# Optimization experiments

Measured on AMD Instinct MI355X. Metric: run time of the kernel, lower is better.

Reference implementation:

```python
"""One inference step (prompt group + sample group) of a 2-layer interleaved hybrid decoder.

Layer i uses token mixer (i mod 2): even layers use a short gated convolution mixer
(LFM2 / Hymba style), odd layers use a multi-scale causal pooling mixer (PoolFormer
style). Each mixer branch is widened Mamba-style: its single combined input projection
also yields a SiLU gate path of the branch width E that multiplies the branch output
before the output projection. There is no separate channel mixer. Each layer is
x <- x + Mixer_i(RMSNorm(x)), followed by one final RMSNorm.

Conv mixer  : [B, C, h, z] = W_in xn ; y = W_out( silu(z) * B * dwconv3_causal(C * h) )
Pool mixer  : [u, z] = W_in xn ; for channel group g with window w_g in (2,4,8,16):
              p_g = mean(u_g over trailing window w_g, clipped at the sequence start) - u_g ;
              q_g = p_g @ W_g ; y = W_out( silu(z) * scale * q )

Inputs:
  x_prompt     (BATCH, SEQ, D_MODEL)            new sequences, positions 0..SEQ-1
  x_sample     (DEC_BATCH, DEC_SEQ, D_MODEL)     new tokens at positions PAST_LEN..PAST_LEN+DEC_SEQ-1
  state_conv   (N_CONV_LAYERS, DEC_BATCH, CONV_WIDTH-1, EXPAND_WIDTH)   last 2 rows of C*h
  state_pool   (N_POOL_LAYERS, DEC_BATCH, POOL_HIST, EXPAND_WIDTH)      last 15 rows of u
  weights (see setup_inputs)
Outputs (tuple):
  y_prompt          (BATCH, SEQ, D_MODEL)
  y_sample          (DEC_BATCH, DEC_SEQ, D_MODEL)
  new_conv_prompt   (N_CONV_LAYERS, BATCH, CONV_WIDTH-1, EXPAND_WIDTH)
  new_conv_sample   (N_CONV_LAYERS, DEC_BATCH, CONV_WIDTH-1, EXPAND_WIDTH)
  new_pool_prompt   (N_POOL_LAYERS, BATCH, POOL_HIST, EXPAND_WIDTH)
  new_pool_sample   (N_POOL_LAYERS, DEC_BATCH, POOL_HIST, EXPAND_WIDTH)
"""
import jax, jax.numpy as jnp
from jax import lax

D_MODEL = 1024
BATCH = 8
SEQ = 2048
DEPTH = 2
DEC_BATCH = 128
DEC_SEQ = 4
PAST_LEN = 16384

EXPAND = 2
EXPAND_WIDTH = EXPAND * D_MODEL
CONV_WIDTH = 3
POOL_WINDOWS = (2, 4, 8, 16)
N_POOL_GROUPS = len(POOL_WINDOWS)
POOL_GROUP_WIDTH = EXPAND_WIDTH // N_POOL_GROUPS
POOL_HIST = max(POOL_WINDOWS) - 1
N_MIXERS = 2
N_CONV_LAYERS = (DEPTH + 1) // 2
N_POOL_LAYERS = DEPTH // 2
RMS_EPS = 1e-6


def rmsnorm(x, g):
    xf = x.astype(jnp.float32)
    r = lax.rsqrt(jnp.mean(xf * xf, axis=-1, keepdims=True) + RMS_EPS)
    return (xf * r * g.astype(jnp.float32)).astype(x.dtype)


def conv_mixer(h, hist, w_in, conv_w, conv_b, w_out):
    T = h.shape[1]
    proj = h @ w_in
    gb, gc, v, z = jnp.split(proj, 4, axis=-1)
    cv = gc * v
    full = jnp.concatenate([hist.astype(cv.dtype), cv], axis=1)
    conv = conv_b
    for k in range(CONV_WIDTH):
        conv = conv + full[:, k:k + T] * conv_w[k]
    y = gb * conv * jax.nn.silu(z)
    out = y @ w_out
    new_hist = full[:, -(CONV_WIDTH - 1):]
    return out, new_hist


def pool_mixer(h, hist, start_pos, w_in, w_grp, scale, w_out):
    b, T, _ = h.shape
    proj = h @ w_in
    u, z = jnp.split(proj, 2, axis=-1)
    full = jnp.concatenate([hist.astype(u.dtype), u], axis=1)
    fullf = full.astype(jnp.float32)
    cs = jnp.concatenate([jnp.zeros((b, 1, EXPAND_WIDTH), jnp.float32),
                          jnp.cumsum(fullf, axis=1)], axis=1)
    P = POOL_HIST
    pos = (start_pos + jnp.arange(T)).astype(jnp.float32)
    diffs = []
    for g, w in enumerate(POOL_WINDOWS):
        sl = slice(g * POOL_GROUP_WIDTH, (g + 1) * POOL_GROUP_WIDTH)
        win = cs[:, P + 1:P + 1 + T, sl] - cs[:, P + 1 - w:P + 1 - w + T, sl]
        cnt = jnp.minimum(jnp.float32(w), pos + 1.0)
        diffs.append(win / cnt[None, :, None] - fullf[:, P:, sl])
    pooled = jnp.stack(diffs, axis=2).astype(u.dtype)
    mixed = jnp.einsum('btgc,gcd->btgd', pooled, w_grp).reshape(b, T, EXPAND_WIDTH)
    y = mixed * scale * jax.nn.silu(z)
    out = y @ w_out
    new_hist = full[:, -P:]
    return out, new_hist


def _stack(lst, b, rows):
    if lst:
        return jnp.stack(lst)
    return jnp.zeros((0, b, rows, EXPAND_WIDTH), jnp.float32)


def trunk(x, conv_hist, pool_hist, start_pos, norm_g, final_norm_g,
          conv_w_in, conv_w, conv_b, conv_w_out,
          pool_w_in, pool_w_grp, pool_scale, pool_w_out):
    b = x.shape[0]
    new_conv, new_pool = [], []
    ia, ib = 0, 0
    for i in range(DEPTH):
        hn = rmsnorm(x, norm_g[i])
        if i % N_MIXERS == 0:
            out, nh = conv_mixer(hn, conv_hist[ia], conv_w_in[ia], conv_w[ia],
                                 conv_b[ia], conv_w_out[ia])
            new_conv.append(nh)
            ia += 1
        else:
            out, nh = pool_mixer(hn, pool_hist[ib], start_pos, pool_w_in[ib],
                                 pool_w_grp[ib], pool_scale[ib], pool_w_out[ib])
            new_pool.append(nh)
            ib += 1
        x = x + out
    return (rmsnorm(x, final_norm_g), _stack(new_conv, b, CONV_WIDTH - 1),
            _stack(new_pool, b, POOL_HIST))


def setup_inputs(seed: int = 0) -> dict:
    key = jax.random.key(seed)
    ks = jax.random.split(key, 14)
    D, E, Gc = D_MODEL, EXPAND_WIDTH, POOL_GROUP_WIDTH
    nrm = jax.random.normal
    return {
        "x_prompt": nrm(ks[0], (BATCH, SEQ, D), jnp.float32),
        "x_sample": nrm(ks[1], (DEC_BATCH, DEC_SEQ, D), jnp.float32),
        "state_conv": nrm(ks[2], (N_CONV_LAYERS, DEC_BATCH, CONV_WIDTH - 1, E), jnp.float32),
        "state_pool": nrm(ks[3], (N_POOL_LAYERS, DEC_BATCH, POOL_HIST, E), jnp.float32),
        "norm_g": 1.0 + 0.02 * nrm(ks[4], (DEPTH, D), jnp.float32),
        "final_norm_g": 1.0 + 0.02 * nrm(ks[5], (D,), jnp.float32),
        "conv_w_in": nrm(ks[6], (N_CONV_LAYERS, D, 4 * E), jnp.float32) * D ** -0.5,
        "conv_w": nrm(ks[7], (N_CONV_LAYERS, CONV_WIDTH, E), jnp.float32) * CONV_WIDTH ** -0.5,
        "conv_b": 0.02 * nrm(ks[8], (N_CONV_LAYERS, E), jnp.float32),
        "conv_w_out": nrm(ks[9], (N_CONV_LAYERS, E, D), jnp.float32) * E ** -0.5,
        "pool_w_in": nrm(ks[10], (N_POOL_LAYERS, D, 2 * E), jnp.float32) * D ** -0.5,
        "pool_w_grp": nrm(ks[11], (N_POOL_LAYERS, N_POOL_GROUPS, Gc, Gc), jnp.float32) * Gc ** -0.5,
        "pool_scale": 1.0 + 0.02 * nrm(ks[12], (N_POOL_LAYERS, E), jnp.float32),
        "pool_w_out": nrm(ks[13], (N_POOL_LAYERS, E, D), jnp.float32) * E ** -0.5,
    }


def reference(x_prompt, x_sample, state_conv, state_pool, norm_g, final_norm_g,
              conv_w_in, conv_w, conv_b, conv_w_out,
              pool_w_in, pool_w_grp, pool_scale, pool_w_out):
    b = x_prompt.shape[0]
    conv_hist0 = jnp.zeros((N_CONV_LAYERS, b, CONV_WIDTH - 1, EXPAND_WIDTH), x_prompt.dtype)
    pool_hist0 = jnp.zeros((N_POOL_LAYERS, b, POOL_HIST, EXPAND_WIDTH), x_prompt.dtype)
    y_prompt, new_conv_prompt, new_pool_prompt = trunk(
        x_prompt, conv_hist0, pool_hist0, 0, norm_g, final_norm_g,
        conv_w_in, conv_w, conv_b, conv_w_out,
        pool_w_in, pool_w_grp, pool_scale, pool_w_out)
    y_sample, new_conv_sample, new_pool_sample = trunk(
        x_sample, state_conv, state_pool, PAST_LEN, norm_g, final_norm_g,
        conv_w_in, conv_w, conv_b, conv_w_out,
        pool_w_in, pool_w_grp, pool_scale, pool_w_out)
    return (y_prompt, y_sample, new_conv_prompt, new_conv_sample,
            new_pool_prompt, new_pool_sample)
```

## Files before the change

kernel.hip:

```cpp
#include <hip/hip_runtime.h>
#include <cstdio>
#include <cstdint>

#define LAS __attribute__((address_space(3)))
#define GAS __attribute__((address_space(1)))
typedef unsigned short bf16_t;
typedef short bf16x8 __attribute__((ext_vector_type(8)));
typedef float f32x4 __attribute__((ext_vector_type(4)));
typedef unsigned u32x4 __attribute__((ext_vector_type(4)));
typedef unsigned u32x2 __attribute__((ext_vector_type(2)));

constexpr int D = 1024, E = 2048, NB = 8, SEQ = 2048, DB = 128, DSEQ = 4;
constexpr int MP = NB * SEQ, MS = DB * DSEQ, M = MP + MS;
constexpr int N1 = 4 * E, N3 = 2 * E, GC = 512, PH = 15;
constexpr float EPS = 1e-6f;
constexpr size_t O_Y = 0, O_NCP = (size_t)M * D, O_NCS = O_NCP + (size_t)NB * 2 * E, O_NPP = O_NCS + (size_t)DB * 2 * E, O_NPS = O_NPP + (size_t)NB * PH * E;
constexpr size_t MiB = 1u << 20;
constexpr size_t WS_CTL = 0, WS_W4T = 1 * MiB, WS_W5T = 3 * MiB, WS_RS0 = 7 * MiB, WS_W3T = 8 * MiB, WS_XB = 16 * MiB, WS_SS1 = 49 * MiB;
constexpr size_t WS_HV = 53 * MiB, WS_PV = 69 * MiB;
constexpr size_t WS_B = 86 * MiB;
constexpr size_t WS_W1T = 152 * MiB;
constexpr size_t WS_HCV = 168 * MiB, WS_PGB = 171 * MiB, WS_PCV = 174 * MiB, WS_SCV = 177 * MiB, WS_SGB = 181 * MiB;
constexpr size_t WS_WUB = 185 * MiB;
constexpr size_t WS_W3U = 189 * MiB;
// ... 398 lines not shown
          for (int i = 0; i < 4; ++i) { r[i] = r0[i]; r[4 + i] = r1[i]; } }
        u32x4 szp[8];
#pragma unroll
        for (int i = 0; i < 8; ++i) {
            const f32x4 z0 = acc[i >> 2][1][i & 3][0] * r[i], z1 = acc[i >> 2][1][i & 3][1] * r[i];
            float sz[8];
#pragma unroll
            for (int j = 0; j < 4; ++j) { sz[j] = z0[j] * sigm(z0[j]); sz[4 + j] = z1[j] * sigm(z1[j]); }
            szp[i] = f32_to_bf8(sz);
        }
        f32x4 ua[8], ub[8];
#pragma unroll
        for (int i = 0; i < 8; ++i) { ua[i] = acc[i >> 2][0][i & 3][0] * r[i]; ub[i] = acc[i >> 2][0][i & 3][1] * r[i]; }
        if (u.pm >= MP / 256) {
            const int s0 = t0 - MP;
#pragma unroll
            for (int i = 0; i < 8; ++i) { float* o = SV + (size_t)(s0 + i) * E + e0; *(f32x4*)o = ua[i]; *(f32x4*)(o + 4) = ub[i]; *(u32x4*)(SSZ + (size_t)(s0 + i) * E + e0) = szp[i]; }
            return;
        }
        const int run = 2 * u.pm + wr;
        if (fr < 2) {
#pragma unroll
            for (int i = 0; i < 8; ++i) { const size_t o = ((size_t)run * 16 + fr * 8 + i) * E + e0; *(f32x4*)(PV + o) = ua[i]; *(f32x4*)(PV + o + 4) = ub[i]; *(u32x4*)(PSZ + o) = szp[i]; }
        }
        if (fr >= 14) {
#pragma unroll
            for (int i = 0; i < 8; ++i) { const int idx = fr * 8 + i - (128 - PH);
                if (idx >= 0) { float* o = HV + ((size_t)run * PH + idx) * E + e0; *(f32x4*)o = ua[i]; *(f32x4*)(o + 4) = ub[i]; } }
        }
        float pp[8][8];
        const int grp = u.pn >> 2;
#pragma unroll
        for (int c = 0; c < 8; ++c) {
            float x[8], p[8];
#pragma unroll
            for (int i = 0; i < 8; ++i) x[i] = c < 4 ? ua[i][c & 3] : ub[i][c & 3];
            if (grp == 0) pool_lane<2>(x, p); else if (grp == 1) pool_lane<4>(x, p); else if (grp == 2) pool_lane<8>(x, p); else pool_lane<16>(x, p);
#pragma unroll
            for (int i = 0; i < 8; ++i) pp[i][c] = p[i];
        }
        const rsrc_t y1r = mk_rsrc(Y1, (unsigned)((size_t)M * E * 2));
        if (fr >= 2) {
#pragma unroll
            for (int i = 0; i < 8; ++i) { float f[8]; bf8_to_f32(szp[i], f);
#pragma unroll
                for (int c = 0; c < 8; ++c) f[c] *= pp[i][c];
                st16_wt(y1r, (unsigned)(((size_t)(t0 + i) * E + e0) * 2), f32_to_bf8(f)); }
        }
    }
};
struct EpiWp {
    bf16_t* W3T;
    __device__ __forceinline__ void operator()(const f32x4 (&acc)[2][2][4][2], const Unit& u, int wr, int wc, int fr, int fq) const {
#pragma unroll
        for (int ai = 0; ai < 2; ++ai)
#pragma unroll
            for (int m = 0; m < 4; ++m) {
// ... 18 lines not shown
                if (GATHER) { const int b = wr * 4 + m; row = b * SEQ + (SEQ - 16) + fr; ok = fr >= 1; dst = out + O_NPP + ((size_t)b * PH + (fr >= 1 ? fr - 1 : 0)) * E; }
                else { row = u.pm * 256 + ai * 128 + wr * 64 + m * 16 + fr; const int rsn = row - MP; dst = out + O_NPS + ((size_t)(rsn >> 2) * PH + (PH - DSEQ) + (rsn & 3)) * E; }
                const f32x4* sp = (const f32x4*)(ssp1 + (size_t)row * 16);
                const f32x4 st = (sp[0] + sp[1]) + (sp[2] + sp[3]);
                const float r = rsqrtf(((st[0] + st[1]) + (st[2] + st[3])) * (1.0f / D) + EPS);
                if (ok) {
#pragma unroll
                    for (int bj = 0; bj < 2; ++bj) { *(f32x4*)(dst + col0 + bj * 128) = acc[ai][bj][m][0] * r; *(f32x4*)(dst + col0 + bj * 128 + 4) = acc[ai][bj][m][1] * r; } }
            }
    }
};
struct EpiHist {
    float* HP;
    __device__ __forceinline__ void operator()(const f32x4 (&acc)[2][2][4][2], const Unit& u, int wr, int wc, int fr, int fq) const {
        const int col0 = u.pn * 256 + wc * 32 + fq * 8;
#pragma unroll
        for (int ai = 0; ai < 2; ++ai)
#pragma unroll
            for (int m = 0; m < 4; ++m) { float* rowp = HP + (size_t)(u.pm * 256 + ai * 128 + wr * 64 + m * 16 + fr) * E + col0;
#pragma unroll
                for (int bj = 0; bj < 2; ++bj) { *(f32x4*)(rowp + bj * 128) = acc[ai][bj][m][0]; *(f32x4*)(rowp + bj * 128 + 4) = acc[ai][bj][m][1]; } }
    }
};

#define XB_TMO      128
#define XB_XCNT(j)  (256  + 64 * (j))
#define XB_XSUB(j)  (1280 + 64 * (j))
#define XB_XGEN(j)  (2304 + 64 * (j))
#define XB_TOP      3328
#define XB_TOPGEN   3392
#define XCD_BAR_WORDS 3456
#define XB_SPIN_CAP (1u << 18)
__device__ __forceinline__ unsigned xb_ld(unsigned* p)              { return __hip_atomic_load(p, __ATOMIC_RELAXED, __HIP_MEMORY_SCOPE_AGENT); }
__device__ __forceinline__ unsigned xb_add(unsigned* p, unsigned v) { return __hip_atomic_fetch_add(p, v, __ATOMIC_RELAXED, __HIP_MEMORY_SCOPE_AGENT); }
__device__ __forceinline__ unsigned xb_xcc_id() { return (unsigned)__builtin_amdgcn_s_getreg((3 << 11) | 20) & 0xFu; }
#define XB_SPIN(cond, bar) do { unsigned _sp = 0; while (cond) { __builtin_amdgcn_s_sleep(1); \
// ... 81 lines not shown
            const float* src = (a < 3 ? conv_w + (size_t)a * E : conv_b) + u.pn * 64 + c4;
            __builtin_amdgcn_global_load_lds((const unsigned*)src, (LAS unsigned*)(t + 1024), 16, 0, 0); }
    }
};
struct SchedG2 {
    int c; unsigned* cnt2;
    __device__ __forceinline__ bool next(int i, Unit& u) const { u.slot = i & 1; if (i == 0) { prompt_unit(c, 4, u); return true; } if (i == 1 && c < 8) { u.pm = 64 + (c >> 2); u.pn = c & 3; return true; } return false; }
    __device__ __forceinline__ void a_ready(const Unit&) const {}
    __device__ __forceinline__ void done(const Unit& u, int) const {
        asm volatile("s_waitcnt vmcnt(0)" ::: "memory"); __builtin_amdgcn_s_barrier();
        if (threadIdx.x == 0) __hip_atomic_fetch_add(cnt2 + 64 * u.pm, 1u, __ATOMIC_RELAXED, __HIP_MEMORY_SCOPE_AGENT); }
};
struct SchedG3 {
    int c; const unsigned* cnt2; const float* ss1; LAS unsigned char* rsb;
    __device__ __forceinline__ bool next(int i, Unit& u) const {
        if (c >= 8) {
            if (i < 4) { u.pm = 8 * (c & 7) + ((c >> 3) & 7); u.pn = 4 * (c >> 6) + i; u.slot = i ? 2 : 0; return true; }
            if (i == 4 && c - 8 < 48) { const int k = c - 8; if (k < 16) { u.pm = 8 * (k & 7); u.pn = 2 + (k >> 3); } else { u.pm = 64 + ((k - 16) >> 4); u.pn = (k - 16) & 15; } u.slot = 1; return true; }
            return false;
        }
        if (i < 2) { u.pm = 8 * c; u.pn = i; u.slot = i ? 2 : 0; return true; }
        return false;
    }
    __device__ __forceinline__ void a_ready(const Unit& u) const {
        if (u.slot & 2) return;
        wait_count(cnt2 + 64 * u.pm, 4u);
        const int t = threadIdx.x;
        if (t < 256) { const f32x4* sp = (const f32x4*)(ss1 + ((size_t)u.pm * 256 + t) * 16);
            const f32x4 st = (sp[0] + sp[1]) + (sp[2] + sp[3]);
            *(LAS float*)(rsb + (u.slot & 1) * 1024 + t * 4) = rsqrtf(((st[0] + st[1]) + (st[2] + st[3])) * (1.0f / D) + EPS); }
    }
    __device__ __forceinline__ void done(const Unit&, int) const {}
};
struct SchedOne {
    int pm, pn; bool has;
    __device__ __forceinline__ bool next(int i, Unit& u) const { u.slot = 0; if (has && i == 0) { u.pm = pm; u.pn = pn; return true; } return false; }
    __device__ __forceinline__ void a_ready(const Unit&) const {}
    __device__ __forceinline__ void done(const Unit&, int) const {}
// ... 15 lines not shown
#pragma unroll
    for (int i = 0; i < W - 1; ++i) s += x[i];
#pragma unroll
    for (int t = 0; t < NT; ++t) {
        s += x[W - 1 + t];
        const float inv = 1.0f / (float)((zero_hist && t + 1 < W) ? t + 1 : W);
        const f32x4 c = x[W - 1 + t];
        u32x2 o; o.x = cvt_pk_bf16((s[0] * inv - c[0]) * bflo(zw[t].x), (s[1] * inv - c[1]) * bfhi(zw[t].x)); o.y = cvt_pk_bf16((s[2] * inv - c[2]) * bflo(zw[t].y), (s[3] * inv - c[3]) * bfhi(zw[t].y));
        *(u32x2*)(y1 + (size_t)t * E) = o;
        s -= x[t];
    }
}
template <int W> __device__ __forceinline__ void pool_slide_smp(const float* hist, const float* cur, const bf16_t* sz, rsrc_t y1r, unsigned y1off) {
    f32x4 xa[W - 1 + DSEQ], xb[W - 1 + DSEQ]; u32x4 zw[DSEQ];
#pragma unroll
    for (int i = 0; i < W - 1; ++i) { const float* hp = hist + (size_t)(PH - (W - 1) + i) * E; xa[i] = *(const f32x4*)hp; xb[i] = *(const f32x4*)(hp + 4); }
#pragma unroll
    for (int t = 0; t < DSEQ; ++t) { xa[W - 1 + t] = *(const f32x4*)(cur + (size_t)t * E); xb[W - 1 + t] = *(const f32x4*)(cur + (size_t)t * E + 4); zw[t] = *(const u32x4*)(sz + (size_t)t * E); }
    f32x4 sa = (f32x4){0.f, 0.f, 0.f, 0.f}, sb = (f32x4){0.f, 0.f, 0.f, 0.f};
#pragma unroll
    for (int i = 0; i < W - 1; ++i) { sa += xa[i]; sb += xb[i]; }
    constexpr float inv = 1.0f / (float)W;
#pragma unroll
    for (int t = 0; t < DSEQ; ++t) {
        sa += xa[W - 1 + t]; sb += xb[W - 1 + t];
        const f32x4 ca = xa[W - 1 + t], cb = xb[W - 1 + t];
        u32x4 o;
        o.x = cvt_pk_bf16((sa[0] * inv - ca[0]) * bflo(zw[t].x), (sa[1] * inv - ca[1]) * bfhi(zw[t].x)); o.y = cvt_pk_bf16((sa[2] * inv - ca[2]) * bflo(zw[t].y), (sa[3] * inv - ca[3]) * bfhi(zw[t].y));
        o.z = cvt_pk_bf16((sb[0] * inv - cb[0]) * bflo(zw[t].z), (sb[1] * inv - cb[1]) * bfhi(zw[t].z)); o.w = cvt_pk_bf16((sb[2] * inv - cb[2]) * bflo(zw[t].w), (sb[3] * inv - cb[3]) * bfhi(zw[t].w));
        st16_wt(y1r, y1off + (unsigned)(t * E * 2), o);
        sa -= xa[t]; sb -= xb[t];
// ... 92 lines not shown
        LAS float* scr = (LAS float*)(lds + wave * 16384);
        constexpr int IT = (D / 64) * (E / 32);
        const int tw = (bx - 96) * 8 + wave, NTW = (G - 96) * 8;
        { constexpr int I4 = (GC / 64) * (GC / 32);
          for (int it = tw; it < 4 * I4; it += NTW) { const int g = it / I4; p0_transpose_item<true>(w_grp + (size_t)g * GC * GC, GC, GC, nullptr, W4T, g * GC, 2, scr, it % I4, lane); }
          const rsrc_t ur = mk_rsrc(WUB, (unsigned)((size_t)D * E * 2));
          for (int it = tw; it < D * 2; it += NTW) { const int k = it >> 1, hf = it & 1; const float sc = norm_g[D + k]; const float* src = w_in2 + (size_t)k * N3 + hf * 1024;
              f32x4 va[2], vb[2];
#pragma unroll
              for (int j = 0; j < 2; ++j) { va[j] = __builtin_nontemporal_load((const f32x4*)(src + (64 * j + lane) * 8)); vb[j] = __builtin_nontemporal_load((const f32x4*)(src + (64 * j + lane) * 8 + 4)); }
#pragma unroll
              for (int j = 0; j < 2; ++j) { u32x4 o; o.x = cvt_pk_bf16(va[j][0] * sc, va[j][1] * sc); o.y = cvt_pk_bf16(va[j][2] * sc, va[j][3] * sc); o.z = cvt_pk_bf16(vb[j][0] * sc, vb[j][1] * sc); o.w = cvt_pk_bf16(vb[j][2] * sc, vb[j][3] * sc);
                  st16_wt(ur, (unsigned)(((size_t)k * E + hf * 1024 + (64 * j + lane) * 8) * 2), o); } }
          asm volatile("s_waitcnt vmcnt(0)" ::: "memory"); __syncthreads();
          if (tid == 0) __hip_atomic_fetch_add(cntW, 1u, __ATOMIC_RELAXED, __HIP_MEMORY_SCOPE_AGENT); }
        for (int it = tw; it < 3 * IT; it += NTW) {
            const int r = it & (IT - 1), kb = r >> 6, nb = r & 63;
            if (it < IT) p0_transpose_item(w_out1, E, D, nullptr, W2T, 0, 2, scr, r, lane);
            else if (it < 2 * IT) p0_transpose_item(w_in2, D, N3, norm_g + D, W3T, 0, 1, scr, kb * (N3 / 32) + 64 + nb, lane);
            else p0_transpose_item(w_in2, D, N3, norm_g + D, W3U, 0, 2, scr, kb * (N3 / 32) + nb, lane);
        }
        for (int it = tw; it < 2048 * 2; it += NTW) {
            const int row = it >> 1, hf = it & 1;
            if (row < DB * PH) CVT_HALF_ROW(st_pool + (size_t)row * E + hf * 1024, SPB + (size_t)row * E + hf * 1024, 1.0f);
            else {
#pragma unroll
                for (int j = 0; j < 4; ++j) *(u32x2*)(SPB + (size_t)row * E + hf * 1024 + (64 * j + lane) * 4) = (u32x2){0u, 0u}; }
        }
    }
    GRID_SYNC();
    {
        PHASE_IDS(); (void)gw;
        Unit u; prompt_unit(bx, 4, u);
        const int c = tid & 255, e = c * 8, run = 2 * u.pm + (tid >> 8);
        float w0[8], w1[8], w2[8], bb[8];
#pragma unroll
        for (int j = 0; j < 8; ++j) { w0[j] = conv_w[e + j]; w1[j] = conv_w[E + e + j]; w2[j] = conv_w[2 * E + e + j]; bb[j] = conv_b[e + j]; }
        float h0[8], h1[8], g0[8], g1[8], c0[8], c1[8];
        if (run & 15) { const float* h = HCV + ((size_t)(run - 1) * 2) * E + e;
// ... 4 lines not shown
            for (int j = 0; j < 8; ++j) { h0[j] = 0.f; h1[j] = 0.f; } }
        const float* pg = PGB + ((size_t)run * 2) * E + e; const float* pc = PCV + ((size_t)run * 2) * E + e;
#pragma unroll
        for (int j = 0; j < 8; ++j) { g0[j] = pg[j]; g1[j] = pg[E + j]; c0[j] = pc[j]; c1[j] = pc[E + j]; }
        float y0[8], y1[8];
#pragma unroll
        for (int j = 0; j < 8; ++j) { y0[j] = g0[j] * (bb[j] + w0[j] * h0[j] + w1[j] * h1[j] + w2[j] * c0[j]); y1[j] = g1[j] * (bb[j] + w0[j] * h1[j] + w1[j] * c0[j] + w2[j] * c1[j]); }
        *(u32x4*)(BB + ((size_t)run * 128) * E + e) = f32_to_bf8(y0); *(u32x4*)(BB + ((size_t)run * 128 + 1) * E + e) = f32_to_bf8(y1);
        asm volatile("s_waitcnt vmcnt(0)" ::: "memory"); __syncthreads();
    }
    {
        pg8::Gemm g{BB, W2T, M, D, E, E, 0, 0, E, 0, 0}; SchedG2 S{bx, cnt2};
        EpiRes<true> Ep{XB, ss1};
        pg8::gemm_phase<EpiRes<true>, SchedG2, true, true, 0>(lds, g, S, Ep);
    }
    {
        pg8::Gemm g{XB, W3T, M, N3, D, D, 0, 0, D, 0, 0}; SchedG3 S{bx, cnt2, ss1, lds + pg8::STAGE_BYTES + 1024};
        Epi3 Ep{lds + pg8::STAGE_BYTES + 1024, BB, HV, PV, PSZ, SV, SSZ};
        pg8::gemm_phase<Epi3, SchedG3, true, true, 1>(lds, g, S, Ep);
    }
    if (bx >= 64 && bx < 128) {
        const int idx = bx - 64;
        pg8::Gemm g{SPB, W4T, 2048, E, GC, E, 1, GC, GC, 0, 0}; SchedOne S{idx >> 3, idx & 7, true};
        EpiHist Ep{HP};
        pg8::gemm_phase<EpiHist, SchedOne, true, true, 0>(lds, g, S, Ep);
    } else if (bx >= 128 && bx < 144) {
        const int idx = bx - 128, pm = 64 + (idx >> 3);
        wait_count(cnt2 + 64 * pm, 4u);
        pg8::Gemm g{XB, W3U, M, E, D, D, 0, 0, D, 0, 0}; SchedOne S{pm, idx & 7, true};
        EpiU<false> Ep{ss1, out};
        pg8::gemm_phase<EpiU<false>, SchedOne, true, true, 0>(lds, g, S, Ep);
    } else if (bx < 8) {
        if (threadIdx.x < 64) { const int t = threadIdx.x; unsigned sp = 0;
            for (;;) { const bool rdy = t >= NB || __hip_atomic_load(cnt2 + 64 * (8 * (t < NB ? t : 0) + 7), __ATOMIC_RELAXED, __HIP_MEMORY_SCOPE_AGENT) >= 4u;
                if (__all(rdy)) break; __builtin_amdgcn_s_sleep(2); if (++sp > (1u << 21)) break; }
            __builtin_amdgcn_fence(__ATOMIC_ACQUIRE, "agent"); asm volatile("s_waitcnt vmcnt(0)" ::: "memory"); }
        __syncthreads();
        pg8::Gemm g{XB, W3U, M, E, D, D, 0, 0, D, 0, 0}; SchedOne S{0, bx, true};
        EpiU<true> Ep{ss1, out};
        pg8::gemm_phase<EpiU<true>, SchedOne, true, true, 2>(lds, g, S, Ep);
    } else if (bx >= 152) {
        { PHASE_IDS(); LAS float* scr = (LAS float*)(lds + wave * 16384);
          for (int it = (bx - 152) * 8 + wave; it < (E / 64) * (D / 32); it += (G - 152) * 8) p0_transpose_item(w_out2, E, D, p_scale, W5T, 0, 2, scr, it, lane); }
        const int tt = (bx - 152) * 512 + threadIdx.x, NTT = (G - 152) * 512;
        for (int i = tt; i < DB * (PH - DSEQ) * (E / 4); i += NTT) {
            const int b = i / ((PH - DSEQ) * (E / 4)), rem = i % ((PH - DSEQ) * (E / 4)), r = rem / (E / 4), c4 = rem % (E / 4);
            *(f32x4*)(out + O_NPS + ((size_t)b * PH + r) * E + c4 * 4) = *(const f32x4*)(st_pool + ((size_t)b * PH + DSEQ + r) * E + c4 * 4);
        }
    }
    GRID_SYNC();
    unsigned* cntS = cnt5 + 64 * 70;
    { PHASE_IDS(); (void)gw;
        Unit u; prompt_unit(bx, 4, u);
        if (tid < 128) { const int item = bx * 128 + tid, b = item >> 8, c8 = item & 255, es = c8 * 8, ws2 = c8 >> 6;
            const float* hp = HP + ((size_t)b * PH) * E + es; const float* cp = SV + ((size_t)b * DSEQ) * E + es; const bf16_t* zp = SSZ + ((size_t)b * DSEQ) * E + es;
            const rsrc_t yr = mk_rsrc(BB + (size_t)MP * E, (unsigned)((size_t)MS * E * 2)); const unsigned yo = (unsigned)((((size_t)b * DSEQ) * E + es) * 2);
            if (ws2 == 0) pool_slide_smp<2>(hp, cp, zp, yr, yo); else if (ws2 == 1) pool_slide_smp<4>(hp, cp, zp, yr, yo);
            else if (ws2 == 2) pool_slide_smp<8>(hp, cp, zp, yr, yo); else pool_slide_smp<16>(hp, cp, zp, yr, yo);
            count_in(cntS + 64 * (bx >> 5), lane); }
        const int e = tid * 4, wsh = wave >> 1;
#pragma unroll 1
        for (int j = 0; j < 2; ++j) { const int r = 2 * u.pm + j;
            if (wsh == 0) pool_fix_run<2>(r, e, HV, PV, PSZ, BB); else if (wsh == 1) pool_fix_run<4>(r, e, HV, PV, PSZ, BB);
            else if (wsh == 2) pool_fix_run<8>(r, e, HV, PV, PSZ, BB); else pool_fix_run<16>(r, e, HV, PV, PSZ, BB); }
        asm volatile("s_waitcnt vmcnt(0)" ::: "memory"); __syncthreads();
    }
    { PHASE_IDS(); (void)gw;
        wait_count(cntS + 64 * (bx >> 5), 64u);
        const int tn = (bx & 7) + 8 * ((bx >> 3) & 3), tm = bx >> 5, fr = lane & 15, fq = lane >> 4;
        const bf16_t* Ap = BB + (size_t)(MP + 64 * tm + fr) * E + 256 * wave + 8 * fq;
        const bf16_t* Bp[2] = {W5T + (size_t)dest_row(2, 32 * tn + fr) * E + 256 * wave + 8 * fq, W5T + (size_t)dest_row(2, 32 * tn + 16 + fr) * E + 256 * wave + 8 * fq};
        f32x4 acc[4][2];
#pragma unroll
        for (int m = 0; m < 4; ++m) { acc[m][0] = (f32x4){0.f, 0.f, 0.f, 0.f}; acc[m][1] = (f32x4){0.f, 0.f, 0.f, 0.f}; }
#pragma unroll
        for (int hf = 0; hf < 2; ++hf) {
            bf16x8 af[4][4], bfr[2][4];
#pragma unroll
            for (int kk = 0; kk < 4; ++kk) {
#pragma unroll
                for (int m = 0; m < 4; ++m) af[m][kk] = *(const bf16x8*)(Ap + (size_t)(16 * m) * E + 32 * (4 * hf + kk));
#pragma unroll
                for (int n = 0; n < 2; ++n) bfr[n][kk] = *(const bf16x8*)(Bp[n] + 32 * (4 * hf + kk));
            }
#pragma unroll
            for (int kk = 0; kk < 4; ++kk)
#pragma unroll
                for (int m = 0; m < 4; ++m)
#pragma unroll
                    for (int n = 0; n < 2; ++n) acc[m][n] = __builtin_amdgcn_mfma_f32_16x16x32_bf16(bfr[n][kk], af[m][kk], acc[m][n], 0, 0, 0);
        }
        LAS f32x4* red = (LAS f32x4*)lds;
#pragma unroll
        for (int m = 0; m < 4; ++m)
#pragma unroll
            for (int n = 0; n < 2; ++n) red[(wave * 8 + m * 2 + n) * 64 + lane] = acc[m][n];
        __syncthreads();
        f32x4 sm = red[wave * 64 + lane];
#pragma unroll
        for (int w = 1; w < 8; ++w) sm += red[(w * 8 + wave) * 64 + lane];
        const int rs = 64 * tm + 16 * (wave >> 1) + fr, col = 32 * tn + 16 * (wave & 1) + 4 * fq;
        const u32x2 xw = *(const u32x2*)(XB + (size_t)(MP + rs) * D + col);
        sm[0] += bflo(xw.x); sm[1] += bfhi(xw.x); sm[2] += bflo(xw.y); sm[3] += bfhi(xw.y);
        st16_wt(mk_rsrc(SLAB, (unsigned)((size_t)MS * D * 4)), (unsigned)(((size_t)rs * D + col) * 4), __builtin_bit_cast(u32x4, sm));
        asm volatile("s_waitcnt vmcnt(0)" ::: "memory"); __syncthreads();
        if (tid == 0) __hip_atomic_fetch_add(cnt5 + 64 * (64 + (tm >> 2)), 1u, __ATOMIC_RELAXED, __HIP_MEMORY_SCOPE_AGENT);
    }
    {
        pg8::Gemm g{BB, W5T, M, D, E, E, 0, 0, E, 0, 0}; SchedG5 S{bx};
        EpiG5 Ep{XB, ss1, cnt5, fin_g, out + O_Y, lds + pg8::STAGE_BYTES + 4096, lds};
        pg8::gemm_phase<EpiG5, SchedG5, true, true, 0>(lds, g, S, Ep);
    }
    if (bx >= 64 && bx < 128) { PHASE_IDS(); (void)gw;
        const int idx = bx - 64, pm = 64 + (idx >> 5);
        wait_count(cnt5 + 64 * pm, 128u);
        const int row = MP + idx * 8 + wave;
        f32x4 ga[2], gb[2];
#pragma unroll
        for (int j = 0; j < 2; ++j) { ga[j] = *(const f32x4*)(fin_g + (64 * j + lane) * 8); gb[j] = *(const f32x4*)(fin_g + (64 * j + lane) * 8 + 4); }
        float v[2][8]; float a = 0.f;
#pragma unroll
        for (int j = 0; j < 2; ++j) { const float* sp = SLAB + (size_t)(row - MP) * D + (64 * j + lane) * 8;
            const f32x4 s0 = *(const f32x4*)sp, s1 = *(const f32x4*)(sp + 4);
#pragma unroll
            for (int e = 0; e < 4; ++e) { v[j][e] = s0[e]; v[j][4 + e] = s1[e]; }
#pragma unroll
            for (int e = 0; e < 8; ++e) a += v[j][e] * v[j][e]; }
        const float r = rsqrtf(wave_sum(a) * (1.0f / D) + EPS);
#pragma unroll
        for (int j = 0; j < 2; ++j) {
            const f32x4 o0 = (f32x4){v[j][0], v[j][1], v[j][2], v[j][3]} * r * ga[j], o1 = (f32x4){v[j][4], v[j][5], v[j][6], v[j][7]} * r * gb[j];
            float* yr = out + O_Y + (size_t)row * D;
            *(f32x4*)(yr + (64 * j + lane) * 8) = o0; *(f32x4*)(yr + (64 * j + lane) * 8 + 4) = o1; }
    }
}

constexpr int LDS_BYTES = 147456;
extern "C" void kernel_launch(void* const* d_in, const int* in_sizes, int n_in, void* d_out, int out_size, void* d_ws, size_t ws_size, hipStream_t stream) {
    static int grid_blocks = 0;
    if (grid_blocks == 0) {
        if (n_in != 14 || ws_size < WS_END) { fprintf(stderr, "kernel_launch: unexpected problem (n_in %d, ws %zu)\n", n_in, ws_size); grid_blocks = -1; return; }
        int dev = 0, cus = 0, per_cu = 0;
        (void)hipGetDevice(&dev);
        (void)hipDeviceGetAttribute(&cus, hipDeviceAttributeMultiprocessorCount, dev);
        if (hipFuncSetAttribute((const void*)fwd_kernel, hipFuncAttributeMaxDynamicSharedMemorySize, LDS_BYTES) != hipSuccess) { fprintf(stderr, "kernel_launch: hipFuncSetAttribute failed\n"); grid_blocks = -1; return; }
        if (hipOccupancyMaxActiveBlocksPerMultiprocessor(&per_cu, (const void*)fwd_kernel, 512, LDS_BYTES) != hipSuccess || per_cu < 1) { fprintf(stderr, "kernel_launch: occupancy query failed or reports %d workgroups per CU; nothing launched\n", per_cu); (void)hipGetLastError(); grid_blocks = -1; return; }
        grid_blocks = cus * 1;
        if (grid_blocks != 256) { fprintf(stderr, "kernel_launch: built for a 256-CU device (static schedules), found %d CUs\n", cus); grid_blocks = -1; return; }
// ... 12 lines not shown
```

Baseline: 582.3 us.

## Replace grid sync with per-panel counters and rebalance sample-path work across blocks

```diff
diff --git a/kernel.hip b/kernel.hip
--- a/kernel.hip
+++ b/kernel.hip
@@ -436,19 +436,24 @@
         for (int i = 0; i < 8; ++i) { ua[i] = acc[i >> 2][0][i & 3][0] * r[i]; ub[i] = acc[i >> 2][0][i & 3][1] * r[i]; }
         if (u.pm >= MP / 256) {
             const int s0 = t0 - MP;
-#pragma unroll
-            for (int i = 0; i < 8; ++i) { float* o = SV + (size_t)(s0 + i) * E + e0; *(f32x4*)o = ua[i]; *(f32x4*)(o + 4) = ub[i]; *(u32x4*)(SSZ + (size_t)(s0 + i) * E + e0) = szp[i]; }
+            const rsrc_t svr = mk_rsrc(SV, (unsigned)((size_t)MS * E * 4)), szr = mk_rsrc(SSZ, (unsigned)((size_t)MS * E * 2));
+#pragma unroll
+            for (int i = 0; i < 8; ++i) { const unsigned o = (unsigned)((size_t)(s0 + i) * E + e0);
+                st16_wt(svr, o * 4, __builtin_bit_cast(u32x4, ua[i])); st16_wt(svr, o * 4 + 16, __builtin_bit_cast(u32x4, ub[i])); st16_wt(szr, o * 2, szp[i]); }
             return;
         }
         const int run = 2 * u.pm + wr;
         if (fr < 2) {
-#pragma unroll
-            for (int i = 0; i < 8; ++i) { const size_t o = ((size_t)run * 16 + fr * 8 + i) * E + e0; *(f32x4*)(PV + o) = ua[i]; *(f32x4*)(PV + o + 4) = ub[i]; *(u32x4*)(PSZ + o) = szp[i]; }
+            const rsrc_t pvr = mk_rsrc(PV, (unsigned)((size_t)NRUN * 16 * E * 4)), pzr = mk_rsrc(PSZ, (unsigned)((size_t)NRUN * 16 * E * 2));
+#pragma unroll
+            for (int i = 0; i < 8; ++i) { const unsigned o = (unsigned)(((size_t)run * 16 + fr * 8 + i) * E + e0);
+                st16_wt(pvr, o * 4, __builtin_bit_cast(u32x4, ua[i])); st16_wt(pvr, o * 4 + 16, __builtin_bit_cast(u32x4, ub[i])); st16_wt(pzr, o * 2, szp[i]); }
         }
         if (fr >= 14) {
+            const rsrc_t hvr = mk_rsrc(HV, (unsigned)((size_t)NRUN * PH * E * 4));
 #pragma unroll
             for (int i = 0; i < 8; ++i) { const int idx = fr * 8 + i - (128 - PH);
-                if (idx >= 0) { float* o = HV + ((size_t)run * PH + idx) * E + e0; *(f32x4*)o = ua[i]; *(f32x4*)(o + 4) = ub[i]; } }
+                if (idx >= 0) { const unsigned o = (unsigned)((((size_t)run * PH + idx) * E + e0) * 4); st16_wt(hvr, o, __builtin_bit_cast(u32x4, ua[i])); st16_wt(hvr, o + 16, __builtin_bit_cast(u32x4, ub[i])); } }
         }
         float pp[8][8];
         const int grp = u.pn >> 2;
@@ -461,8 +466,8 @@
 #pragma unroll
             for (int i = 0; i < 8; ++i) pp[i][c] = p[i];
         }
-        const rsrc_t y1r = mk_rsrc(Y1, (unsigned)((size_t)M * E * 2));
         if (fr >= 2) {
+            const rsrc_t y1r = mk_rsrc(Y1, (unsigned)((size_t)M * E * 2));
 #pragma unroll
             for (int i = 0; i < 8; ++i) { float f[8]; bf8_to_f32(szp[i], f);
 #pragma unroll
@@ -511,12 +516,13 @@
     float* HP;
     __device__ __forceinline__ void operator()(const f32x4 (&acc)[2][2][4][2], const Unit& u, int wr, int wc, int fr, int fq) const {
         const int col0 = u.pn * 256 + wc * 32 + fq * 8;
+        const rsrc_t hr = mk_rsrc(HP, (unsigned)((size_t)2048 * E * 4));
 #pragma unroll
         for (int ai = 0; ai < 2; ++ai)
 #pragma unroll
-            for (int m = 0; m < 4; ++m) { float* rowp = HP + (size_t)(u.pm * 256 + ai * 128 + wr * 64 + m * 16 + fr) * E + col0;
-#pragma unroll
-                for (int bj = 0; bj < 2; ++bj) { *(f32x4*)(rowp + bj * 128) = acc[ai][bj][m][0]; *(f32x4*)(rowp + bj * 128 + 4) = acc[ai][bj][m][1]; } }
+            for (int m = 0; m < 4; ++m) { const unsigned ro = (unsigned)(((size_t)(u.pm * 256 + ai * 128 + wr * 64 + m * 16 + fr) * E + col0) * 4);
+#pragma unroll
+                for (int bj = 0; bj < 2; ++bj) { st16_wt(hr, ro + bj * 512, __builtin_bit_cast(u32x4, acc[ai][bj][m][0])); st16_wt(hr, ro + bj * 512 + 16, __builtin_bit_cast(u32x4, acc[ai][bj][m][1])); } }
     }
 };
 
@@ -628,14 +634,20 @@
 struct SchedG3 {
     int c; const unsigned* cnt2; const float* ss1; LAS unsigned char* rsb;
     __device__ __forceinline__ bool next(int i, Unit& u) const {
-        if (c >= 8) {
-            if (i < 4) { u.pm = 8 * (c & 7) + ((c >> 3) & 7); u.pn = 4 * (c >> 6) + i; u.slot = i ? 2 : 0; return true; }
-            if (i == 4 && c - 8 < 48) { const int k = c - 8; if (k < 16) { u.pm = 8 * (k & 7); u.pn = 2 + (k >> 3); } else { u.pm = 64 + ((k - 16) >> 4); u.pn = (k - 16) & 15; } u.slot = 1; return true; }
-            return false;
-        }
-        if (i < 2) { u.pm = 8 * c; u.pn = i; u.slot = i ? 2 : 0; return true; }
+        const int x = c & 7, j = (c >> 3) & 7, q = c >> 6;
+        if (c < 8) { if (i >= 2) return false; u.pm = 8 * c; u.pn = i; u.slot = i ? 2 : 0; return true; }
+        const bool smp = (j == 0 && q == 3) || (j == 1 && q <= 2), shed = j == 0 && (q == 1 || q == 2);
+        if (smp) {
+            if (i > 4) return false;
+            if (i == 2) { const int sidx = j == 0 ? x : 8 + 8 * q + x; u.pm = 64 + (sidx >> 4); u.pn = sidx & 15; u.slot = 1; return true; }
+            const int o = i < 2 ? i : i - 1; u.pm = 8 * x + j; u.pn = 4 * q + o; u.slot = i ? 2 : 0; return true;
+        }
+        if (i < 4) { u.pm = 8 * x + j; u.pn = 4 * q + i; u.slot = i ? 2 : 0; return true; }
+        if (i == 4 && shed) { u.pm = 8 * x; u.pn = 1 + q; u.slot = 2; return true; }
         return false;
     }
+    __device__ __forceinline__ int panel_units() const { const int j = (c >> 3) & 7, q = c >> 6; return c < 8 ? 2 : (j == 0 && (q == 1 || q == 2)) ? 5 : 4; }
+    __device__ __forceinline__ bool has_sample() const { const int j = (c >> 3) & 7, q = c >> 6; return c >= 8 && ((j == 0 && q == 3) || (j == 1 && q <= 2)); }
     __device__ __forceinline__ void a_ready(const Unit& u) const {
         if (u.slot & 2) return;
         wait_count(cnt2 + 64 * u.pm, 4u);
@@ -681,7 +693,7 @@
 template <int W> __device__ __forceinline__ void pool_slide_smp(const float* hist, const float* cur, const bf16_t* sz, rsrc_t y1r, unsigned y1off) {
     f32x4 xa[W - 1 + DSEQ], xb[W - 1 + DSEQ]; u32x4 zw[DSEQ];
 #pragma unroll
-    for (int i = 0; i < W - 1; ++i) { const float* hp = hist + (size_t)(PH - (W - 1) + i) * E; xa[i] = *(const f32x4*)hp; xb[i] = *(const f32x4*)(hp + 4); }
+    for (int i = 0; i < W - 1; ++i) { const float* hp = hist + (size_t)(PH - (W - 1) + i) * DB * E; xa[i] = *(const f32x4*)hp; xb[i] = *(const f32x4*)(hp + 4); }
 #pragma unroll
     for (int t = 0; t < DSEQ; ++t) { xa[W - 1 + t] = *(const f32x4*)(cur + (size_t)t * E); xb[W - 1 + t] = *(const f32x4*)(cur + (size_t)t * E + 4); zw[t] = *(const u32x4*)(sz + (size_t)t * E); }
     f32x4 sa = (f32x4){0.f, 0.f, 0.f, 0.f}, sb = (f32x4){0.f, 0.f, 0.f, 0.f};
@@ -804,15 +816,16 @@
                   st16_wt(ur, (unsigned)(((size_t)k * E + hf * 1024 + (64 * j + lane) * 8) * 2), o); } }
           asm volatile("s_waitcnt vmcnt(0)" ::: "memory"); __syncthreads();
           if (tid == 0) __hip_atomic_fetch_add(cntW, 1u, __ATOMIC_RELAXED, __HIP_MEMORY_SCOPE_AGENT); }
-        for (int it = tw; it < 3 * IT; it += NTW) {
+        for (int it = tw; it < 4 * IT; it += NTW) {
             const int r = it & (IT - 1), kb = r >> 6, nb = r & 63;
-            if (it < IT) p0_transpose_item(w_out1, E, D, nullptr, W2T, 0, 2, scr, r, lane);
+            if (it >= 3 * IT) p0_transpose_item(w_out2, E, D, p_scale, W5T, 0, 2, scr, r, lane);
+            else if (it < IT) p0_transpose_item(w_out1, E, D, nullptr, W2T, 0, 2, scr, r, lane);
             else if (it < 2 * IT) p0_transpose_item(w_in2, D, N3, norm_g + D, W3T, 0, 1, scr, kb * (N3 / 32) + 64 + nb, lane);
             else p0_transpose_item(w_in2, D, N3, norm_g + D, W3U, 0, 2, scr, kb * (N3 / 32) + nb, lane);
         }
         for (int it = tw; it < 2048 * 2; it += NTW) {
-            const int row = it >> 1, hf = it & 1;
-            if (row < DB * PH) CVT_HALF_ROW(st_pool + (size_t)row * E + hf * 1024, SPB + (size_t)row * E + hf * 1024, 1.0f);
+            const int row = it >> 1, hf = it & 1, drow = row < DB * PH ? (row % PH) * DB + row / PH : row;
+            if (row < DB * PH) CVT_HALF_ROW(st_pool + (size_t)row * E + hf * 1024, SPB + (size_t)drow * E + hf * 1024, 1.0f);
             else {
 #pragma unroll
                 for (int j = 0; j < 4; ++j) *(u32x2*)(SPB + (size_t)row * E + hf * 1024 + (64 * j + lane) * 4) = (u32x2){0u, 0u}; }
@@ -847,50 +860,58 @@
         EpiRes<true> Ep{XB, ss1};
         pg8::gemm_phase<EpiRes<true>, SchedG2, true, true, 0>(lds, g, S, Ep);
     }
+    const int jq = (bx >> 3) & 7;
+    unsigned* cntG3 = cnt2 + 16384;
+    unsigned* cntSV = cnt5 + 64 * 82; unsigned* cntHP = cnt5 + 64 * 83; unsigned* cntS2 = cnt5 + 64 * 84; unsigned* cntSL = cnt5 + 64 * 85;
     {
         pg8::Gemm g{XB, W3T, M, N3, D, D, 0, 0, D, 0, 0}; SchedG3 S{bx, cnt2, ss1, lds + pg8::STAGE_BYTES + 1024};
         Epi3 Ep{lds + pg8::STAGE_BYTES + 1024, BB, HV, PV, PSZ, SV, SSZ};
         pg8::gemm_phase<Epi3, SchedG3, true, true, 1>(lds, g, S, Ep);
-    }
-    if (bx >= 64 && bx < 128) {
-        const int idx = bx - 64;
-        pg8::Gemm g{SPB, W4T, 2048, E, GC, E, 1, GC, GC, 0, 0}; SchedOne S{idx >> 3, idx & 7, true};
+        if (threadIdx.x == 0) { __hip_atomic_fetch_add(cntG3 + 64 * (8 * (bx & 7) + jq), (unsigned)S.panel_units(), __ATOMIC_RELAXED, __HIP_MEMORY_SCOPE_AGENT);
+            if (S.has_sample()) __hip_atomic_fetch_add(cntSV, 1u, __ATOMIC_RELAXED, __HIP_MEMORY_SCOPE_AGENT); }
+    }
+    { const int i2 = (bx >> 6) * 8 + (bx & 7);
+      const int hidx = (jq == 2 && i2 >= 16) ? i2 - 16 : bx < 8 ? 16 + bx : (jq == 3 && i2 < 6) ? 24 + i2 : -1;
+      if (jq == 2 && i2 < 16) {
+        const int pm = 64 + (i2 >> 3);
+        wait_count(cnt2 + 64 * pm, 4u);
+        pg8::Gemm g{XB, W3U, M, E, D, D, 0, 0, D, 0, 0}; SchedOne S{pm, i2 & 7, true};
+        EpiU<false> Ep{ss1, out};
+        pg8::gemm_phase<EpiU<false>, SchedOne, true, true, 0>(lds, g, S, Ep);
+      } else if (hidx >= 0) {
+        const int hpm = hidx < 16 ? hidx >> 1 : hidx < 24 ? 4 + ((hidx - 16) >> 1) : hidx < 28 ? 6 + ((hidx - 24) >> 1) : 7;
+        const int hpn = (hidx < 16 ? 6 : hidx < 24 ? 4 : hidx < 28 ? 2 : 0) + (hidx & 1);
+        pg8::Gemm g{SPB, W4T, 2048, E, GC, E, 1, GC, GC, 0, 0}; SchedOne S{hpm, hpn, true};
         EpiHist Ep{HP};
         pg8::gemm_phase<EpiHist, SchedOne, true, true, 0>(lds, g, S, Ep);
-    } else if (bx >= 128 && bx < 144) {
-        const int idx = bx - 128, pm = 64 + (idx >> 3);
-        wait_count(cnt2 + 64 * pm, 4u);
-        pg8::Gemm g{XB, W3U, M, E, D, D, 0, 0, D, 0, 0}; SchedOne S{pm, idx & 7, true};
-        EpiU<false> Ep{ss1, out};
-        pg8::gemm_phase<EpiU<false>, SchedOne, true, true, 0>(lds, g, S, Ep);
-    } else if (bx < 8) {
+        if (threadIdx.x == 0) __hip_atomic_fetch_add(cntHP, 1u, __ATOMIC_RELAXED, __HIP_MEMORY_SCOPE_AGENT);
+      }
+    }
+    if (false) {
+    } else if (jq == 1 && bx >= 192) {
         if (threadIdx.x < 64) { const int t = threadIdx.x; unsigned sp = 0;
             for (;;) { const bool rdy = t >= NB || __hip_atomic_load(cnt2 + 64 * (8 * (t < NB ? t : 0) + 7), __ATOMIC_RELAXED, __HIP_MEMORY_SCOPE_AGENT) >= 4u;
                 if (__all(rdy)) break; __builtin_amdgcn_s_sleep(2); if (++sp > (1u << 21)) break; }
             __builtin_amdgcn_fence(__ATOMIC_ACQUIRE, "agent"); asm volatile("s_waitcnt vmcnt(0)" ::: "memory"); }
         __syncthreads();
-        pg8::Gemm g{XB, W3U, M, E, D, D, 0, 0, D, 0, 0}; SchedOne S{0, bx, true};
+        pg8::Gemm g{XB, W3U, M, E, D, D, 0, 0, D, 0, 0}; SchedOne S{0, bx & 7, true};
         EpiU<true> Ep{ss1, out};
         pg8::gemm_phase<EpiU<true>, SchedOne, true, true, 2>(lds, g, S, Ep);
-    } else if (bx >= 152) {
-        { PHASE_IDS(); LAS float* scr = (LAS float*)(lds + wave * 16384);
-          for (int it = (bx - 152) * 8 + wave; it < (E / 64) * (D / 32); it += (G - 152) * 8) p0_transpose_item(w_out2, E, D, p_scale, W5T, 0, 2, scr, it, lane); }
+    }
+    if (bx >= 152) {
         const int tt = (bx - 152) * 512 + threadIdx.x, NTT = (G - 152) * 512;
         for (int i = tt; i < DB * (PH - DSEQ) * (E / 4); i += NTT) {
             const int b = i / ((PH - DSEQ) * (E / 4)), rem = i % ((PH - DSEQ) * (E / 4)), r = rem / (E / 4), c4 = rem % (E / 4);
             *(f32x4*)(out + O_NPS + ((size_t)b * PH + r) * E + c4 * 4) = *(const f32x4*)(st_pool + ((size_t)b * PH + DSEQ + r) * E + c4 * 4);
         }
     }
-    GRID_SYNC();
-    unsigned* cntS = cnt5 + 64 * 70;
     { PHASE_IDS(); (void)gw;
         Unit u; prompt_unit(bx, 4, u);
-        if (tid < 128) { const int item = bx * 128 + tid, b = item >> 8, c8 = item & 255, es = c8 * 8, ws2 = c8 >> 6;
-            const float* hp = HP + ((size_t)b * PH) * E + es; const float* cp = SV + ((size_t)b * DSEQ) * E + es; const bf16_t* zp = SSZ + ((size_t)b * DSEQ) * E + es;
-            const rsrc_t yr = mk_rsrc(BB + (size_t)MP * E, (unsigned)((size_t)MS * E * 2)); const unsigned yo = (unsigned)((((size_t)b * DSEQ) * E + es) * 2);
-            if (ws2 == 0) pool_slide_smp<2>(hp, cp, zp, yr, yo); else if (ws2 == 1) pool_slide_smp<4>(hp, cp, zp, yr, yo);
-            else if (ws2 == 2) pool_slide_smp<8>(hp, cp, zp, yr, yo); else pool_slide_smp<16>(hp, cp, zp, yr, yo);
-            count_in(cntS + 64 * (bx >> 5), lane); }
+        if (tid < 64) { unsigned sp = 0;
+            for (;;) { const bool rdy = lane >= 2 || (lane == 1 && jq == 0) || __hip_atomic_load(cntG3 + 64 * (u.pm - lane), __ATOMIC_RELAXED, __HIP_MEMORY_SCOPE_AGENT) >= 16u;
+                if (__all(rdy)) break; __builtin_amdgcn_s_sleep(8); if (++sp > (1u << 19)) break; }
+            __builtin_amdgcn_fence(__ATOMIC_ACQUIRE, "agent"); asm volatile("s_waitcnt vmcnt(0)" ::: "memory"); }
+        __syncthreads();
         const int e = tid * 4, wsh = wave >> 1;
 #pragma unroll 1
         for (int j = 0; j < 2; ++j) { const int r = 2 * u.pm + j;
@@ -898,73 +919,109 @@
             else if (wsh == 2) pool_fix_run<8>(r, e, HV, PV, PSZ, BB); else pool_fix_run<16>(r, e, HV, PV, PSZ, BB); }
         asm volatile("s_waitcnt vmcnt(0)" ::: "memory"); __syncthreads();
     }
-    { PHASE_IDS(); (void)gw;
-        wait_count(cntS + 64 * (bx >> 5), 64u);
-        const int tn = (bx & 7) + 8 * ((bx >> 3) & 3), tm = bx >> 5, fr = lane & 15, fq = lane >> 4;
-        const bf16_t* Ap = BB + (size_t)(MP + 64 * tm + fr) * E + 256 * wave + 8 * fq;
-        const bf16_t* Bp[2] = {W5T + (size_t)dest_row(2, 32 * tn + fr) * E + 256 * wave + 8 * fq, W5T + (size_t)dest_row(2, 32 * tn + 16 + fr) * E + 256 * wave + 8 * fq};
-        f32x4 acc[4][2];
-#pragma unroll
-        for (int m = 0; m < 4; ++m) { acc[m][0] = (f32x4){0.f, 0.f, 0.f, 0.f}; acc[m][1] = (f32x4){0.f, 0.f, 0.f, 0.f}; }
-#pragma unroll
-        for (int hf = 0; hf < 2; ++hf) {
-            bf16x8 af[4][4], bfr[2][4];
-#pragma unroll
-            for (int kk = 0; kk < 4; ++kk) {
-#pragma unroll
-                for (int m = 0; m < 4; ++m) af[m][kk] = *(const bf16x8*)(Ap + (size_t)(16 * m) * E + 32 * (4 * hf + kk));
-#pragma unroll
-                for (int n = 0; n < 2; ++n) bfr[n][kk] = *(const bf16x8*)(Bp[n] + 32 * (4 * hf + kk));
-            }
-#pragma unroll
-            for (int kk = 0; kk < 4; ++kk)
-#pragma unroll
-                for (int m = 0; m < 4; ++m)
-#pragma unroll
-                    for (int n = 0; n < 2; ++n) acc[m][n] = __builtin_amdgcn_mfma_f32_16x16x32_bf16(bfr[n][kk], af[m][kk], acc[m][n], 0, 0, 0);
-        }
-        LAS f32x4* red = (LAS f32x4*)lds;
-#pragma unroll
-        for (int m = 0; m < 4; ++m)
-#pragma unroll
-            for (int n = 0; n < 2; ++n) red[(wave * 8 + m * 2 + n) * 64 + lane] = acc[m][n];
-        __syncthreads();
-        f32x4 sm = red[wave * 64 + lane];
-#pragma unroll
-        for (int w = 1; w < 8; ++w) sm += red[(w * 8 + wave) * 64 + lane];
-        const int rs = 64 * tm + 16 * (wave >> 1) + fr, col = 32 * tn + 16 * (wave & 1) + 4 * fq;
-        const u32x2 xw = *(const u32x2*)(XB + (size_t)(MP + rs) * D + col);
-        sm[0] += bflo(xw.x); sm[1] += bfhi(xw.x); sm[2] += bflo(xw.y); sm[3] += bfhi(xw.y);
-        st16_wt(mk_rsrc(SLAB, (unsigned)((size_t)MS * D * 4)), (unsigned)(((size_t)rs * D + col) * 4), __builtin_bit_cast(u32x4, sm));
-        asm volatile("s_waitcnt vmcnt(0)" ::: "memory"); __syncthreads();
-        if (tid == 0) __hip_atomic_fetch_add(cnt5 + 64 * (64 + (tm >> 2)), 1u, __ATOMIC_RELAXED, __HIP_MEMORY_SCOPE_AGENT);
-    }
     {
         pg8::Gemm g{BB, W5T, M, D, E, E, 0, 0, E, 0, 0}; SchedG5 S{bx};
-        EpiG5 Ep{XB, ss1, cnt5, fin_g, out + O_Y, lds + pg8::STAGE_BYTES + 4096, lds};
+        EpiG5 Ep{XB, (float*)(ws + WS_SCV), cnt5, fin_g, out + O_Y, lds + pg8::STAGE_BYTES + 4096, lds};
         pg8::gemm_phase<EpiG5, SchedG5, true, true, 0>(lds, g, S, Ep);
     }
-    if (bx >= 64 && bx < 128) { PHASE_IDS(); (void)gw;
-        const int idx = bx - 64, pm = 64 + (idx >> 5);
-        wait_count(cnt5 + 64 * pm, 128u);
-        const int row = MP + idx * 8 + wave;
+    if (jq == 4 || jq == 5) { PHASE_IDS(); (void)gw;
+        const int sidx = (jq - 4) * 32 + (bx >> 6) * 8 + (bx & 7);
+        if (tid < 64) { unsigned sp = 0;
+            for (;;) { const bool rdy = lane >= 2 || __hip_atomic_load(lane == 0 ? cntSV : cntHP, __ATOMIC_RELAXED, __HIP_MEMORY_SCOPE_AGENT) >= (lane == 0 ? 32u : 30u);
+                if (__all(rdy)) break; __builtin_amdgcn_s_sleep(16); if (++sp > (1u << 18)) break; }
+            __builtin_amdgcn_fence(__ATOMIC_ACQUIRE, "agent"); asm volatile("s_waitcnt vmcnt(0)" ::: "memory"); }
+        __syncthreads();
+        const int b = sidx * 2 + (tid >> 8), c8 = tid & 255, es = c8 * 8, ws2 = c8 >> 6;
+        const float* hp = HP + (size_t)b * E + es; const float* cp = SV + ((size_t)b * DSEQ) * E + es; const bf16_t* zp = SSZ + ((size_t)b * DSEQ) * E + es;
+        const rsrc_t yr = mk_rsrc(BB + (size_t)MP * E, (unsigned)((size_t)MS * E * 2)); const unsigned yo = (unsigned)((((size_t)b * DSEQ) * E + es) * 2);
+        if (ws2 == 0) pool_slide_smp<2>(hp, cp, zp, yr, yo); else if (ws2 == 1) pool_slide_smp<4>(hp, cp, zp, yr, yo);
+        else if (ws2 == 2) pool_slide_smp<8>(hp, cp, zp, yr, yo); else pool_slide_smp<16>(hp, cp, zp, yr, yo);
+        asm volatile("s_waitcnt vmcnt(0)" ::: "memory"); __syncthreads();
+        if (tid < 16) { unsigned old = 0; if (tid == 0) old = __hip_atomic_fetch_add(cntS2, 1u, __ATOMIC_RELAXED, __HIP_MEMORY_SCOPE_AGENT);
+            old = __builtin_amdgcn_readfirstlane(old);
+            if (old == 63u) __hip_atomic_store(cnt5 + 64 * (90 + tid), 1u, __ATOMIC_RELAXED, __HIP_MEMORY_SCOPE_AGENT); }
+    }
+    { const int tl = jq >= 4 ? (jq - 4) * 32 + (bx >> 6) * 8 + (bx & 7) : -1;
+      if (tl >= 0) { PHASE_IDS(); (void)gw;
+        if (tid < 64) { unsigned sp = 0;
+            for (;;) { const bool rdy = lane >= 3 || __hip_atomic_load(lane == 0 ? cnt5 + 64 * (90 + (bx & 15)) : cnt2 + 64 * (63 + lane), __ATOMIC_RELAXED, __HIP_MEMORY_SCOPE_AGENT) >= (lane == 0 ? 1u : 4u);
+                if (__all(rdy)) break; __builtin_amdgcn_s_sleep(32); if (++sp > (1u << 18)) break; }
+            __builtin_amdgcn_fence(__ATOMIC_ACQUIRE, "agent"); asm volatile("s_waitcnt vmcnt(0)" ::: "memory"); }
+        __syncthreads();
+        const int tm = tl >> 4, tn = tl & 15, fr = lane & 15, fq = lane >> 4;
+        const bf16_t* Ap = BB + (size_t)(MP + 64 * tm + fr) * E + 256 * wave + 8 * fq;
+        const bf16_t* Bp[4];
+#pragma unroll
+        for (int n = 0; n < 4; ++n) Bp[n] = W5T + (size_t)dest_row(2, 64 * tn + 16 * n + fr) * E + 256 * wave + 8 * fq;
+        f32x4 acc[4][4];
+#pragma unroll
+        for (int m = 0; m < 4; ++m)
+#pragma unroll
+            for (int n = 0; n < 4; ++n) acc[m][n] = (f32x4){0.f, 0.f, 0.f, 0.f};
+#pragma unroll
+        for (int hf = 0; hf < 2; ++hf) {
+            bf16x8 af[4][4], bfr[4][4];
+#pragma unroll
+            for (int kk = 0; kk < 4; ++kk) {
+#pragma unroll
+                for (int m = 0; m < 4; ++m) af[m][kk] = *(const bf16x8*)(Ap + (size_t)(16 * m) * E + 32 * (4 * hf + kk));
+#pragma unroll
+                for (int n = 0; n < 4; ++n) bfr[n][kk] = *(const bf16x8*)(Bp[n] + 32 * (4 * hf + kk));
+            }
+#pragma unroll
+            for (int kk = 0; kk < 4; ++kk)
+#pragma unroll
+                for (int m = 0; m < 4; ++m)
+#pragma unroll
+                    for (int n = 0; n < 4; ++n) acc[m][n] = __builtin_amdgcn_mfma_f32_16x16x32_bf16(bfr[n][kk], af[m][kk], acc[m][n], 0, 0, 0);
+        }
+        LAS f32x4* red = (LAS f32x4*)lds;
+#pragma unroll
+        for (int m = 0; m < 4; ++m)
+#pragma unroll
+            for (int n = 0; n < 4; ++n) red[(wave * 16 + m * 4 + n) * 64 + lane] = acc[m][n];
+        __syncthreads();
+#pragma unroll
+        for (int q = 0; q < 2; ++q) { const int blk = wave * 2 + q, m = blk >> 2, n = blk & 3;
+            f32x4 sm = red[blk * 64 + lane];
+#pragma unroll
+            for (int w = 1; w < 8; ++w) sm += red[(w * 16 + blk) * 64 + lane];
+            const int rs = 64 * tm + 16 * m + fr, col = 64 * tn + 16 * n + 4 * fq;
+            const u32x2 xw = *(const u32x2*)(XB + (size_t)(MP + rs) * D + col);
+            sm[0] += bflo(xw.x); sm[1] += bfhi(xw.x); sm[2] += bflo(xw.y); sm[3] += bfhi(xw.y);
+            st16_wt(mk_rsrc(SLAB, (unsigned)((size_t)MS * D * 4)), (unsigned)(((size_t)rs * D + col) * 4), __builtin_bit_cast(u32x4, sm)); }
+        asm volatile("s_waitcnt vmcnt(0)" ::: "memory"); __syncthreads();
+        if (tid < 4) { unsigned old = 0; if (tid == 0) old = __hip_atomic_fetch_add(cntSL, 1u, __ATOMIC_RELAXED, __HIP_MEMORY_SCOPE_AGENT);
+            old = __builtin_amdgcn_readfirstlane(old);
+            if (old == 127u) __hip_atomic_store(cnt5 + 64 * (106 + tid), 1u, __ATOMIC_RELAXED, __HIP_MEMORY_SCOPE_AGENT); }
+      } }
+    if (jq == 3) { PHASE_IDS(); (void)gw;
+        if (tid < 64) { unsigned sp = 0;
+            while (__hip_atomic_load(cnt5 + 64 * (106 + (bx & 3)), __ATOMIC_RELAXED, __HIP_MEMORY_SCOPE_AGENT) < 1u) { __builtin_amdgcn_s_sleep(64); if (++sp > (1u << 17)) break; }
+            __builtin_amdgcn_fence(__ATOMIC_ACQUIRE, "agent"); asm volatile("s_waitcnt vmcnt(0)" ::: "memory"); }
+        __syncthreads();
+        const int fidx = (bx >> 6) * 8 + (bx & 7);
         f32x4 ga[2], gb[2];
 #pragma unroll
         for (int j = 0; j < 2; ++j) { ga[j] = *(const f32x4*)(fin_g + (64 * j + lane) * 8); gb[j] = *(const f32x4*)(fin_g + (64 * j + lane) * 8 + 4); }
-        float v[2][8]; float a = 0.f;
-#pragma unroll
-        for (int j = 0; j < 2; ++j) { const float* sp = SLAB + (size_t)(row - MP) * D + (64 * j + lane) * 8;
-            const f32x4 s0 = *(const f32x4*)sp, s1 = *(const f32x4*)(sp + 4);
-#pragma unroll
-            for (int e = 0; e < 4; ++e) { v[j][e] = s0[e]; v[j][4 + e] = s1[e]; }
-#pragma unroll
-            for (int e = 0; e < 8; ++e) a += v[j][e] * v[j][e]; }
-        const float r = rsqrtf(wave_sum(a) * (1.0f / D) + EPS);
-#pragma unroll
-        for (int j = 0; j < 2; ++j) {
-            const f32x4 o0 = (f32x4){v[j][0], v[j][1], v[j][2], v[j][3]} * r * ga[j], o1 = (f32x4){v[j][4], v[j][5], v[j][6], v[j][7]} * r * gb[j];
-            float* yr = out + O_Y + (size_t)row * D;
-            *(f32x4*)(yr + (64 * j + lane) * 8) = o0; *(f32x4*)(yr + (64 * j + lane) * 8 + 4) = o1; }
+#pragma unroll 1
+        for (int rr = 0; rr < 2; ++rr) {
+            const int row = MP + fidx * 16 + wave * 2 + rr;
+            float v[2][8]; float a = 0.f;
+#pragma unroll
+            for (int j = 0; j < 2; ++j) { const float* sp = SLAB + (size_t)(row - MP) * D + (64 * j + lane) * 8;
+                const f32x4 s0 = *(const f32x4*)sp, s1 = *(const f32x4*)(sp + 4);
+#pragma unroll
+                for (int e = 0; e < 4; ++e) { v[j][e] = s0[e]; v[j][4 + e] = s1[e]; }
+#pragma unroll
+                for (int e = 0; e < 8; ++e) a += v[j][e] * v[j][e]; }
+            const float r = rsqrtf(wave_sum(a) * (1.0f / D) + EPS);
+#pragma unroll
+            for (int j = 0; j < 2; ++j) {
+                const f32x4 o0 = (f32x4){v[j][0], v[j][1], v[j][2], v[j][3]} * r * ga[j], o1 = (f32x4){v[j][4], v[j][5], v[j][6], v[j][7]} * r * gb[j];
+                float* yr = out + O_Y + (size_t)row * D;
+                *(f32x4*)(yr + (64 * j + lane) * 8) = o0; *(f32x4*)(yr + (64 * j + lane) * 8 + 4) = o1; }
+        }
     }
 }
 
```

After: 575.3 us. Within noise of the previous version (-1.2%).
